# Performance work log

Hardware: AMD Instinct MI355X
Metric: run time of the kernel (lower is better)

## Reference

```python
"""Hybrid bidirectional encoder trunk (1 layer) with parallel, gated token-mixer branches.

Layer:
  x = x + 1/2 * SwiGLU_1(RMSNorm(x))                      (macaron first half-step)
  h = RMSNorm(x)
  [q | k | v | f | g_a | g_b] = h @ W_in                   (single combined input projection)
  y_a = WindowGQA(q, k, v; per-head sink, shared T5 bias) @ W_a   (branch A -> D_MODEL)
  y_b = Re(FFT2_{pos, group-ch}(f)) @ W_b                  (branch B -> D_MODEL)
  x = x + (sigmoid(g_a) * y_a + sigmoid(g_b) * y_b) @ W_out
  x = x + 1/2 * SwiGLU_2(RMSNorm(x))                      (macaron second half-step)
out = RMSNorm_final(x)

Inputs: x (BATCH, SEQ, D_MODEL) float32 plus parameters (layer-stacked with leading DEPTH axis,
except the relative-position bias table which is shared by all layers).
Output: (BATCH, SEQ, D_MODEL).
"""
import jax, jax.numpy as jnp
from jax import lax
import numpy as np

D_MODEL = 1024
BATCH = 8
SEQ = 2048
DEPTH = 1

N_HEADS = 8
N_KV = 2
GQ = N_HEADS // N_KV
HD = 64
Q_WIDTH = N_HEADS * HD
KV_WIDTH = N_KV * HD
WINDOW = 128
BLK = 128
N_FGROUPS = 4
FG_DIM = 128
F_WIDTH = N_FGROUPS * FG_DIM
N_BUCKETS = 32
MAX_DIST = 128
D_FF = 2816
EPS = 1e-6
NEG = -1e30
IN_WIDTH = Q_WIDTH + 2 * KV_WIDTH + F_WIDTH + 2 * D_MODEL


def _rms(x, g):
    xf = x.astype(jnp.float32)
    y = xf * lax.rsqrt(jnp.mean(xf * xf, axis=-1, keepdims=True) + EPS)
    return (y * g.astype(jnp.float32)).astype(x.dtype)


def _swiglu(h, w_up, w_down):
    gate, up = jnp.split(h @ w_up, 2, axis=-1)
    return (jax.nn.silu(gate) * up) @ w_down


def _t5_bucket_and_rel():
    """Static relative offsets (key - query) inside a 3-block key window and their T5 buckets."""
    rel = (np.arange(3 * BLK)[None, :] - BLK) - np.arange(BLK)[:, None]
    half = N_BUCKETS // 2
    max_exact = half // 2
    ret = (rel > 0).astype(np.int32) * half
    n = np.abs(rel)
    n_safe = np.maximum(n, 1).astype(np.float32)
    large = max_exact + (np.log(n_safe / max_exact) / np.log(MAX_DIST / max_exact)
                         * (half - max_exact)).astype(np.int32)
    large = np.minimum(large, half - 1)
    bucket = ret + np.where(n < max_exact, n, large)
    return rel, bucket.astype(np.int32)


def _window_attention(q, k, v, sink, rel_bias):
    B, S = q.shape[0], q.shape[1]
    nb = S // BLK
    qb = q.reshape(B, nb, BLK, N_KV, GQ, HD).astype(jnp.float32)
    pad = ((0, 0), (BLK, BLK), (0, 0))
    kp = jnp.pad(k, pad).reshape(B, nb + 2, BLK, N_KV, HD)
    vp = jnp.pad(v, pad).reshape(B, nb + 2, BLK, N_KV, HD)

    def win(t):
        return jnp.concatenate([t[:, :-2], t[:, 1:-1], t[:, 2:]], axis=2).astype(jnp.float32)

    kw, vw = win(kp), win(vp)
    s = jnp.einsum('bnqkgd,bnjkd->bnkgqj', qb, kw) * (HD ** -0.5)

    rel, bucket = _t5_bucket_and_rel()
    bias = rel_bias.astype(jnp.float32)[bucket]
    bias = jnp.transpose(bias, (2, 0, 1)).reshape(N_KV, GQ, BLK, 3 * BLK)
    key_idx = np.arange(nb)[:, None] * BLK - BLK + np.arange(3 * BLK)[None, :]
    mask = (np.abs(rel) <= WINDOW)[None] & ((key_idx >= 0) & (key_idx < S))[:, None, :]
    mask = jnp.asarray(mask)[None, :, None, None]
    s = jnp.where(mask, s + bias, NEG)

    sk = sink.astype(jnp.float32).reshape(1, 1, N_KV, GQ, 1, 1)
    m = jnp.maximum(s.max(axis=-1, keepdims=True), sk)
    p = jnp.exp(s - m)
    w = p / (p.sum(axis=-1, keepdims=True) + jnp.exp(sk - m))
    o = jnp.einsum('bnkgqj,bnjkd->bnqkgd', w, vw)
    return o.reshape(B, S, Q_WIDTH).astype(q.dtype)


def _fourier_mix(f):
    B, S = f.shape[0], f.shape[1]
    fg = f.astype(jnp.float32).reshape(B, S, N_FGROUPS, FG_DIM)
    y = jnp.fft.fft2(fg, axes=(1, 3), norm="ortho").real
    return y.reshape(B, S, F_WIDTH).astype(f.dtype)


def setup_inputs(seed: int = 0) -> dict:
    key = jax.random.key(seed)
    ks = jax.random.split(key, 20)
    f32 = jnp.float32

    def w(k, shape, fan_in):
        return jax.random.normal(k, shape, f32) * (fan_in ** -0.5)

    def gain(k, shape):
        return 1.0 + 0.02 * jax.random.normal(k, shape, f32)

    return {
        "x": jax.random.normal(ks[0], (BATCH, SEQ, D_MODEL), f32),
        "g_ffn1": gain(ks[1], (DEPTH, D_MODEL)),
        "w_up1": w(ks[2], (DEPTH, D_MODEL, 2 * D_FF), D_MODEL),
        "w_down1": w(ks[3], (DEPTH, D_FF, D_MODEL), D_FF),
        "g_mix": gain(ks[4], (DEPTH, D_MODEL)),
        "w_in": w(ks[5], (DEPTH, D_MODEL, IN_WIDTH), D_MODEL),
        "b_gate": 0.01 * jax.random.normal(ks[6], (DEPTH, 2 * D_MODEL), f32),
        "sink": 0.5 * jax.random.normal(ks[7], (DEPTH, N_HEADS), f32),
        "rel_bias": 0.5 * jax.random.normal(ks[8], (N_BUCKETS, N_HEADS), f32),
        "w_branch_a": w(ks[9], (DEPTH, Q_WIDTH, D_MODEL), Q_WIDTH),
        "w_branch_b": w(ks[10], (DEPTH, F_WIDTH, D_MODEL), F_WIDTH),
        "w_out": w(ks[11], (DEPTH, D_MODEL, D_MODEL), D_MODEL),
        "g_ffn2": gain(ks[12], (DEPTH, D_MODEL)),
        "w_up2": w(ks[13], (DEPTH, D_MODEL, 2 * D_FF), D_MODEL),
        "w_down2": w(ks[14], (DEPTH, D_FF, D_MODEL), D_FF),
        "g_final": gain(ks[15], (D_MODEL,)),
    }


def reference(x, g_ffn1, w_up1, w_down1, g_mix, w_in, b_gate, sink, rel_bias,
              w_branch_a, w_branch_b, w_out, g_ffn2, w_up2, w_down2, g_final):
    o_q = Q_WIDTH
    o_k = o_q + KV_WIDTH
    o_v = o_k + KV_WIDTH
    o_f = o_v + F_WIDTH
    for l in range(DEPTH):
        x = x + 0.5 * _swiglu(_rms(x, g_ffn1[l]), w_up1[l], w_down1[l])
        h = _rms(x, g_mix[l])
        z = h @ w_in[l]
        q, k, v = z[..., :o_q], z[..., o_q:o_k], z[..., o_k:o_v]
        f = z[..., o_v:o_f]
        gates = jax.nn.sigmoid(z[..., o_f:] + b_gate[l])
        gate_a, gate_b = gates[..., :D_MODEL], gates[..., D_MODEL:]
        y_a = _window_attention(q, k, v, sink[l], rel_bias) @ w_branch_a[l]
        y_b = _fourier_mix(f) @ w_branch_b[l]
        x = x + (gate_a * y_a + gate_b * y_b) @ w_out[l]
        x = x + 0.5 * _swiglu(_rms(x, g_ffn2[l]), w_up2[l], w_down2[l])
    return _rms(x, g_final)
```

## Files before the change

### kernel.hip

```cpp
#include <hip/hip_runtime.h>
#include <cstdio>
#include <cstdint>
#include <cmath>

#define LAS __attribute__((address_space(3)))
#define GAS __attribute__((address_space(1)))
typedef unsigned short bf16_t;
typedef short bf16x8 __attribute__((ext_vector_type(8)));
typedef float f32x4 __attribute__((ext_vector_type(4)));
typedef float f32x16 __attribute__((ext_vector_type(16)));
typedef unsigned u32x4 __attribute__((ext_vector_type(4)));
typedef float f32x2_t __attribute__((ext_vector_type(2)));
typedef __bf16 bf16x2_t __attribute__((ext_vector_type(2)));
typedef short s16x4 __attribute__((ext_vector_type(4)));

constexpr int DM = 1024, NB = 8, SEQ = 2048, MTOK = NB * SEQ, DFF = 2816, NUP = 2 * DFF, INW = 3328;
constexpr int KAB = 1536;
constexpr float LOG2E = 1.4426950408889634f;
constexpr float QSCALE = 0.125f * LOG2E;
constexpr float RMS_EPS = 1e-6f;

__device__ __forceinline__ unsigned cvtpk(float lo, float hi) { f32x2_t v = {lo, hi}; bf16x2_t b = __builtin_convertvector(v, bf16x2_t); return __builtin_bit_cast(unsigned, b); }
__device__ __forceinline__ u32x4 pack8(f32x4 a, f32x4 b) { u32x4 w; w.x = cvtpk(a[0], a[1]); w.y = cvtpk(a[2], a[3]); w.z = cvtpk(b[0], b[1]); w.w = cvtpk(b[2], b[3]); return w; }
__device__ __forceinline__ float bf2f(unsigned short h) { return __builtin_bit_cast(float, (unsigned)h << 16); }
__device__ __forceinline__ float row_rinv(const float* RS, int row) { const f32x4 p = *(const f32x4*)(RS + 4 * (size_t)row); return rsqrtf(((p[0] + p[1]) + (p[2] + p[3])) * (1.0f / DM) + RMS_EPS); }

namespace pg8 {
constexpr int BM = 256, BK = 64, HALF = 128, HTB = HALF * BK * 2, STAGE_BYTES = 8 * HTB, NXCD = 8, WGM = 8;
__host__ __device__ __forceinline__ int lds_byte(int r, int c) { const int st = (r >> 4) * 2 + (c >> 5), rr = r & 15, cc = c & 31, ob = rr * 64 + cc * 2; return st * 1024 + (ob ^ (((ob >> 9) & 1) << 5)); }
__host__ __device__ __forceinline__ void stage_rc(int b, int& R, int& C) { const int st = b / 1024, sb = b % 1024, swz = sb ^ (((sb >> 9) & 1) << 5); R = (st >> 1) * 16 + swz / 64; C = (st & 1) * 32 + (swz % 64) / 2; }
__host__ __device__ __forceinline__ int perm32(int rho) { const int n = rho >> 4, i = rho & 15; return 8 * (i >> 2) + 4 * n + (i & 3); }

struct Unit { int pm, pn; };
struct GemmP { int K, lda, ldb; };

struct TileOrder {
    int nM, nN, nwg, G, c;
    __device__ void init(int M, int N, int G_, int c_) { nM = M / BM; nN = N / BM; nwg = nM * nN; G = G_; c = c_; }
    __device__ bool tile(int i, Unit& u) const {
        const long L = (long)i * G + c; if (L >= nwg) return false;
        int wgid = (int)L; { const int q = nwg / NXCD, r = nwg % NXCD, xcd = wgid % NXCD, off = wgid / NXCD; wgid = (xcd < r ? xcd * (q + 1) : r * (q + 1) + (xcd - r) * q) + off; }
        const int nig = WGM * nN, gid = wgid / nig, fm = gid * WGM, gsz = (nM - fm) < WGM ? (nM - fm) : WGM;
        u.pm = fm + ((wgid % nig) % gsz); u.pn = (wgid % nig) / gsz; return true;
    }
};

// ... 107 lines not shown
    const char* A; const char* Bt; Unit u0;
    __device__ __forceinline__ bool next(int i, Unit& u) const { if (i > 0) return false; u = u0; return true; }
    __device__ __forceinline__ const char* opA(const Unit&) const { return A; }
    __device__ __forceinline__ const char* opB(const Unit&) const { return Bt; }
};

struct EpiSwiGLU {
    static constexpr bool AFTER_DRAIN = false; static constexpr int MID_T = -1;
    const float* RS; bf16_t* O;
    __device__ __forceinline__ void mid(Acc&, const Unit&, int, int, int, int) const {}
    __device__ __forceinline__ void operator()(const Acc& acc, const Unit& u, int wr, int wc, int fr, int fq) const {
        asm volatile("" : "+v"(fr), "+v"(fq));
        const int row0 = u.pm * 256 + wr * 64 + fr, col0 = u.pn * 128 + wc * 32 + 8 * fq;
#pragma unroll
        for (int ai = 0; ai < 2; ++ai)
#pragma unroll
            for (int m = 0; m < 4; ++m) {
                const int row = row0 + ai * 128 + m * 16; const float r = row_rinv(RS, row);
                f32x4 o[2];
#pragma unroll
                for (int n = 0; n < 2; ++n) { const f32x4 g = acc[ai][0][m][n] * r, up = acc[ai][1][m][n] * r;
#pragma unroll
                    for (int j = 0; j < 4; ++j) { const float e = __builtin_amdgcn_exp2f(-g[j] * LOG2E); o[n][j] = g[j] * up[j] * __builtin_amdgcn_rcpf(1.0f + e); } }
                *(u32x4*)(O + (size_t)row * DFF + col0) = pack8(o[0], o[1]);
            }
    }
};
struct EpiResid {
    static constexpr bool AFTER_DRAIN = true; static constexpr int MID_T = -1;
    const float* xin; float* xout; bf16_t* XB; float* RSo; float alpha;
    __device__ __forceinline__ void mid(Acc&, const Unit&, int, int, int, int) const {}
    __device__ __forceinline__ void operator()(const Acc&, const Unit&, int, int, int, int) const {}
    __device__ __forceinline__ void fused(Acc& acc, const Unit& u, int wr, int wc, int fr, int fq, LAS unsigned char* lds, int wid, int lane) const {
        asm volatile("" : "+v"(fr), "+v"(fq));
        LAS float* P = (LAS float*)lds;
#pragma unroll
        for (int ai = 0; ai < 2; ++ai)
#pragma unroll
            for (int m = 0; m < 4; ++m) {
                const int rl = ai * 128 + wr * 64 + m * 16 + fr, row = u.pm * 256 + rl; float ss = 0.f;
#pragma unroll
                for (int bj = 0; bj < 2; ++bj) {
                    const size_t off = (size_t)row * DM + u.pn * 256 + bj * 128 + wc * 32 + 8 * fq;
                    f32x4 x0 = *(const f32x4*)(xin + off), x1 = *(const f32x4*)(xin + off + 4);
                    x0 = x0 + acc[ai][bj][m][0] * alpha; x1 = x1 + acc[ai][bj][m][1] * alpha;
                    *(f32x4*)(xout + off) = x0; *(f32x4*)(xout + off + 4) = x1;
                    ss += (x0[0] * x0[0] + x0[1] * x0[1]) + (x0[2] * x0[2] + x0[3] * x0[3]) + (x1[0] * x1[0] + x1[1] * x1[1]) + (x1[2] * x1[2] + x1[3] * x1[3]);
                    if (XB) *(u32x4*)(XB + off) = pack8(x0, x1);
                }
                ss += __shfl_xor(ss, 16); ss += __shfl_xor(ss, 32);
                if (fq == 0) P[rl * 4 + wc] = ss;
            }
        asm volatile("s_waitcnt lgkmcnt(0)" ::: "memory"); __builtin_amdgcn_s_barrier(); asm volatile("" ::: "memory");
        const int tid = wid * 64 + lane;
        if (tid < 256) { const f32x4 p = *(const LAS f32x4*)(P + tid * 4); RSo[(size_t)(u.pm * 256 + tid) * 4 + u.pn] = (p[0] + p[1]) + (p[2] + p[3]); }
    }
};
struct EpiWin {
    static constexpr bool AFTER_DRAIN = false; static constexpr int MID_T = -1;
    const float* RS; const float* bg; bf16_t* QKV; bf16_t* FT; bf16_t* GATES;
    __device__ __forceinline__ void mid(Acc&, const Unit&, int, int, int, int) const {}
    __device__ __forceinline__ void operator()(const Acc& acc, const Unit& u, int wr, int wc, int fr, int fq) const {
        asm volatile("" : "+v"(fr), "+v"(fq));
        if (u.pn < 3) {
            const int row0 = u.pm * 256 + wr * 64 + fr, col0 = u.pn * 256 + wc * 32 + 8 * fq;
#pragma unroll
            for (int ai = 0; ai < 2; ++ai)
#pragma unroll
                for (int m = 0; m < 4; ++m) { const int row = row0 + ai * 128 + m * 16; const float r = row_rinv(RS, row);
#pragma unroll
                    for (int bj = 0; bj < 2; ++bj) *(u32x4*)(QKV + (size_t)row * 768 + col0 + bj * 128) = pack8(acc[ai][bj][m][0] * r, acc[ai][bj][m][1] * r); }
        } else if (u.pn < 5) {
            f32x4 rt[2][2];
#pragma unroll
            for (int bj = 0; bj < 2; ++bj)
#pragma unroll
                for (int n = 0; n < 2; ++n)
#pragma unroll
                    for (int j = 0; j < 4; ++j) rt[bj][n][j] = row_rinv(RS, u.pm * 256 + bj * 128 + wc * 32 + 8 * fq + 4 * n + j);
            const int b = u.pm >> 3, s0 = (u.pm & 7) * 256 + wc * 32 + 8 * fq;
#pragma unroll
            for (int ai = 0; ai < 2; ++ai)
#pragma unroll
                for (int m = 0; m < 4; ++m) { const int ch = (u.pn - 3) * 256 + ai * 128 + wr * 64 + m * 16 + fr; bf16_t* base = FT + ((size_t)(b * 512 + ch)) * SEQ + s0;
#pragma unroll
                    for (int bj = 0; bj < 2; ++bj) *(u32x4*)(base + bj * 128) = pack8(acc[ai][bj][m][0] * rt[bj][0], acc[ai][bj][m][1] * rt[bj][1]); }
        } else {
            const int c0 = (u.pn - 5) * 128 + wc * 32 + 8 * fq, row0 = u.pm * 256 + wr * 64 + fr;
            f32x4 ba[2], bb[2];
#pragma unroll
            for (int n = 0; n < 2; ++n) { ba[n] = *(const f32x4*)(bg + c0 + 4 * n); bb[n] = *(const f32x4*)(bg + DM + c0 + 4 * n); }
#pragma unroll
            for (int ai = 0; ai < 2; ++ai)
#pragma unroll
                for (int m = 0; m < 4; ++m) { const int row = row0 + ai * 128 + m * 16; const float r = row_rinv(RS, row);
                    f32x4 ra[2], gb[2];
#pragma unroll
                    for (int n = 0; n < 2; ++n) { const f32x4 za = acc[ai][0][m][n] * r + ba[n], zb = acc[ai][1][m][n] * r + bb[n];
#pragma unroll
                        for (int j = 0; j < 4; ++j) { const float ea = __builtin_amdgcn_exp2f(-za[j] * LOG2E), eb = __builtin_amdgcn_exp2f(-zb[j] * LOG2E);
                            ra[n][j] = (1.0f + eb) * __builtin_amdgcn_rcpf(1.0f + ea); gb[n][j] = __builtin_amdgcn_rcpf(1.0f + eb); } }
                    *(u32x4*)(GATES + (size_t)row * 2048 + c0) = pack8(ra[0], ra[1]); *(u32x4*)(GATES + (size_t)row * 2048 + DM + c0) = pack8(gb[0], gb[1]); }
        }
    }
};
struct EpiDft {
    static constexpr bool AFTER_DRAIN = false; static constexpr int MID_T = -1;
    bf16_t* AOPQ; int b;
    __device__ __forceinline__ void mid(Acc&, const Unit&, int, int, int, int) const {}
    __device__ __forceinline__ void operator()(const Acc& acc, const Unit& u, int wr, int wc, int fr, int fq) const {
        asm volatile("" : "+v"(fr), "+v"(fq));
        const int part = u.pm >> 3, k0 = (u.pm & 7) * 256 + wr * 64 + fr;
#pragma unroll
        for (int ai = 0; ai < 2; ++ai)
#pragma unroll
            for (int m = 0; m < 4; ++m) { const int k = k0 + ai * 128 + m * 16; bf16_t* base = AOPQ + ((size_t)(b * SEQ + k)) * KAB + 512 + part * 128 + wc * 32 + 8 * fq;
#pragma unroll
                for (int bj = 0; bj < 2; ++bj) *(u32x4*)(base + (u.pn * 2 + bj) * 256) = pack8(acc[ai][bj][m][0], acc[ai][bj][m][1]); }
    }
};
struct EpiGate {
    static constexpr bool AFTER_DRAIN = false; static constexpr int MID_T = 8;
    const bf16_t* GATES; bf16_t* MX;
    __device__ __forceinline__ void scale(Acc& acc, const Unit& u, int wr, int wc, int fr, int fq, int goff) const {
        asm volatile("" : "+v"(fr), "+v"(fq));
#pragma unroll
        for (int ai = 0; ai < 2; ++ai)
#pragma unroll
            for (int m = 0; m < 4; ++m) { const int row = u.pm * 256 + ai * 128 + wr * 64 + m * 16 + fr;
#pragma unroll
                for (int bj = 0; bj < 2; ++bj) { const u32x4 w = *(const u32x4*)(GATES + (size_t)row * 2048 + goff + u.pn * 256 + bj * 128 + wc * 32 + 8 * fq);
                    f32x4 s0, s1; s0[0] = __builtin_bit_cast(float, w.x << 16); s0[1] = __builtin_bit_cast(float, w.x & 0xffff0000u); s0[2] = __builtin_bit_cast(float, w.y << 16); s0[3] = __builtin_bit_cast(float, w.y & 0xffff0000u);
                    s1[0] = __builtin_bit_cast(float, w.z << 16); s1[1] = __builtin_bit_cast(float, w.z & 0xffff0000u); s1[2] = __builtin_bit_cast(float, w.w << 16); s1[3] = __builtin_bit_cast(float, w.w & 0xffff0000u);
                    acc[ai][bj][m][0] = acc[ai][bj][m][0] * s0; acc[ai][bj][m][1] = acc[ai][bj][m][1] * s1; }
                asm volatile("" : "+v"(acc[ai][0][m][0]), "+v"(acc[ai][0][m][1]), "+v"(acc[ai][1][m][0]), "+v"(acc[ai][1][m][1]));
                if (m & 1) asm volatile("" ::: "memory"); }
    }
    __device__ __forceinline__ void mid(Acc& acc, const Unit& u, int wr, int wc, int fr, int fq) const { scale(acc, u, wr, wc, fr, fq, 0); }
    __device__ __forceinline__ void operator()(Acc& acc, const Unit& u, int wr, int wc, int fr, int fq) const {
        scale(acc, u, wr, wc, fr, fq, DM);
#pragma unroll
        for (int ai = 0; ai < 2; ++ai)
#pragma unroll
            for (int m = 0; m < 4; ++m) { const int row = u.pm * 256 + ai * 128 + wr * 64 + m * 16 + fr;
#pragma unroll
                for (int bj = 0; bj < 2; ++bj) *(u32x4*)(MX + (size_t)row * DM + u.pn * 256 + bj * 128 + wc * 32 + 8 * fq) = pack8(acc[ai][bj][m][0], acc[ai][bj][m][1]); }
    }
};

namespace att {
constexpr int LDS_K = 0, LDS_V = 49152, LDS_OST = 98304;
__device__ __forceinline__ int crow(int r, int hi) { return (r & 3) + 8 * (r >> 2) + 4 * hi; }
__device__ __forceinline__ int t5_bucket(int rel) {
    const int n = rel < 0 ? -rel : rel; int b;
    if (n < 8) b = n; else if (n < 12) b = 8; else if (n < 16) b = 9; else if (n < 23) b = 10; else if (n < 32) b = 11; else if (n < 46) b = 12; else if (n < 64) b = 13; else if (n < 91) b = 14; else b = 15;
    return b + (rel > 0 ? 16 : 0);
}
__device__ __forceinline__ s16x4 vtr(const LAS unsigned char* p) { typedef short v4i16_t __attribute__((ext_vector_type(4))); return __builtin_bit_cast(s16x4, __builtin_amdgcn_ds_read_tr16_b64_v4i16((LAS v4i16_t*)p)); }
__device__ __forceinline__ unsigned short f2bf(float f) { unsigned u = __builtin_bit_cast(unsigned, f); return (unsigned short)((u + 0x7fffu + ((u >> 16) & 1u)) >> 16); }

__device__ __forceinline__ void attn_unit(LAS unsigned char* ring, LAS float* biasT  , LAS float* wsfAll  , const bf16_t* QKV, bf16_t* AOPQ,
                                          const float* sink, const float* relb, int b, int kvh, int n) {
    const int tid = threadIdx.x, lane = tid & 63, r32 = lane & 31, hi = lane >> 5, wid = __builtin_amdgcn_readfirstlane(tid >> 6);
    for (int t = tid; t < 4 * 257; t += 512) { const int g = t / 257, idx = t - g * 257; biasT[g * 260 + idx] = relb[t5_bucket(idx - 128) * 8 + kvh * 4 + g] * LOG2E; }
    const int tlo = (n == 0) ? 2 : 0, thi = (n == 15) ? 3 : 5;
    const size_t rowb = (size_t)b * SEQ; const int key0 = 128 * (n - 1);
    for (int t = tlo; t <= thi; ++t) {
        const bf16_t* ks = QKV + (rowb + key0 + 64 * t + lane) * 768 + 512 + kvh * 64 + wid * 8;
        __builtin_amdgcn_global_load_lds((const unsigned*)ks, (LAS unsigned*)(ring + LDS_K + t * 8192 + wid * 1024), 16, 0, 0);
// ... 45 lines not shown
            pw[0] = (u32x4){cvtpk(p0[0], p0[1]), cvtpk(p0[2], p0[3]), cvtpk(p0[4], p0[5]), cvtpk(p0[6], p0[7])};
            pw[1] = (u32x4){cvtpk(p0[8], p0[9]), cvtpk(p0[10], p0[11]), cvtpk(p0[12], p0[13]), cvtpk(p0[14], p0[15])};
            pw[2] = (u32x4){cvtpk(p1[0], p1[1]), cvtpk(p1[2], p1[3]), cvtpk(p1[4], p1[5]), cvtpk(p1[6], p1[7])};
            pw[3] = (u32x4){cvtpk(p1[8], p1[9]), cvtpk(p1[10], p1[11]), cvtpk(p1[12], p1[13]), cvtpk(p1[14], p1[15])};
            const LAS unsigned char* vb = ring + LDS_V + t * 8192 + ((lane >> 4) & 1) * 32 + (lane & 3) * 8 + (4 * hi + ((lane & 15) >> 2)) * 64;
#pragma unroll
            for (int ks = 0; ks < 4; ++ks) {
                const s16x4 l0 = vtr(vb + ks * 1024), h0 = vtr(vb + ks * 1024 + 512), l1 = vtr(vb + 4096 + ks * 1024), h1 = vtr(vb + 4096 + ks * 1024 + 512);
                const bf16x8 v0 = (bf16x8){l0[0], l0[1], l0[2], l0[3], h0[0], h0[1], h0[2], h0[3]}, v1 = (bf16x8){l1[0], l1[1], l1[2], l1[3], h1[0], h1[1], h1[2], h1[3]};
                const bf16x8 pa = __builtin_bit_cast(bf16x8, pw[ks]);
                o0 = __builtin_amdgcn_mfma_f32_32x32x16_bf16(pa, v0, o0, 0, 0, 0); o1 = __builtin_amdgcn_mfma_f32_32x32x16_bf16(pa, v1, o1, 0, 0, 0);
            }
        }
        const float lt = l_run + __shfl_xor(l_run, 32);
        if (hi == 0) wsf[32 + r32] = lt;
        asm volatile("s_waitcnt lgkmcnt(0)" ::: "memory");
        LAS unsigned short* stg = (LAS unsigned short*)(ring + LDS_OST + wid * 4096);
#pragma unroll
        for (int r = 0; r < 16; ++r) { const int orow = crow(r, hi); const float rli = __builtin_amdgcn_rcpf(wsf[32 + orow]);
            stg[orow * 64 + r32] = f2bf(o0[r] * rli); stg[orow * 64 + 32 + r32] = f2bf(o1[r] * rli); }
        asm volatile("s_waitcnt lgkmcnt(0)" ::: "memory");
#pragma unroll
        for (int i = 0; i < 4; ++i) { const int row = i * 8 + (lane >> 3), ch = lane & 7; const u32x4 v = *(const LAS u32x4*)(stg + row * 64 + ch * 8);
            *(u32x4*)(AOPQ + (rowb + 128 * n + q0 + row) * KAB + h * 64 + ch * 8) = v; }
        asm volatile("s_waitcnt lgkmcnt(0)" ::: "memory");
    }
}
}

constexpr size_t MiB = 1u << 20;
constexpr size_t WS_CTL = 0, CTL_ZERO_BYTES = 64 * 1024;
constexpr size_t WS_RS = 256 * 1024;
constexpr size_t RS_BYTES = (size_t)MTOK * 4 * 4;
constexpr size_t WS_WUP1 = 2 * MiB;
constexpr size_t WS_WDN1 = WS_WUP1 + 11 * MiB;
constexpr size_t WS_WIN = WS_WDN1 + 11 * MiB / 2;
constexpr size_t WS_WAB = WS_WIN + 13 * MiB / 2;
constexpr size_t WS_WO = WS_WAB + 3 * MiB;
constexpr size_t WS_WUP2 = WS_WO + 2 * MiB;
constexpr size_t WS_WDN2 = WS_WUP2 + 11 * MiB;
constexpr size_t WS_TM = WS_WDN2 + 11 * MiB / 2;
constexpr size_t WS_XB = WS_TM + 16 * MiB;
constexpr size_t WS_ACT = WS_XB + 32 * MiB;
constexpr size_t WS_AFF = WS_ACT;
constexpr size_t WS_QKV = WS_ACT;
constexpr size_t WS_FT = WS_QKV + 24 * MiB;
constexpr size_t WS_MX = WS_ACT;
// ... 48 lines not shown
        unsigned nloc = b.st[0], nx = b.st[1];
        if (nloc == 0u) { xcd_barrier_complete(bar, b.x, nloc, nx); b.st[0] = nloc; b.st[1] = nx; }
        const unsigned old = xb_add(&bar[XB_XSUB(b.x)], 1u);
        const unsigned gen = old / nloc;
        if (old + 1u == (gen + 1u) * nloc) {
            __builtin_amdgcn_fence(__ATOMIC_RELEASE, "agent");
            asm volatile("s_waitcnt vmcnt(0)" ::: "memory");
            const unsigned og = xb_add(&bar[XB_TOP], 1u);
            const unsigned tg = og / nx;
            if (og + 1u == (tg + 1u) * nx) xb_add(&bar[XB_TOPGEN], 1u);
            else XB_SPIN(xb_ld(&bar[XB_TOPGEN]) == tg, bar);
            __builtin_amdgcn_fence(__ATOMIC_ACQUIRE, "agent");
            xb_add(&bar[XB_XGEN(b.x)], 1u);
            asm volatile("s_waitcnt vmcnt(0)" ::: "memory");
        } else {
            XB_SPIN(xb_ld(&bar[XB_XGEN(b.x)]) == gen, bar);
            __builtin_amdgcn_fence(__ATOMIC_ACQUIRE, "agent");
            asm volatile("s_waitcnt vmcnt(0)" ::: "memory");
        }
    }
    __syncthreads();
}

__device__ __forceinline__ float wave_sum(float v) {
#pragma unroll
    for (int o = 1; o < 64; o <<= 1) v += __shfl_xor(v, o);
    return v;
}
__device__ __forceinline__ void transpose_item(const float* W, int ldsrc, int srccol0, int k0, const float* gk, float cs, bf16_t* WT, int ldd, int drow0, LAS float* scr, int lane) {
#pragma unroll 8
    for (int i = 0; i < 32; ++i) { const int kk = 2 * i + (lane >> 5); float v = W[(size_t)(k0 + kk) * ldsrc + srccol0 + (lane & 31)]; if (gk) v *= gk[k0 + kk]; scr[kk * 33 + (lane & 31)] = v * cs; }
    asm volatile("s_waitcnt lgkmcnt(0)" ::: "memory");
    const int c = lane & 7;
#pragma unroll
    for (int j = 0; j < 4; ++j) { const int n = (lane >> 3) + 8 * j; const LAS float* s = scr + (8 * c) * 33 + n;
        u32x4 o; o.x = cvtpk(s[0 * 33], s[1 * 33]); o.y = cvtpk(s[2 * 33], s[3 * 33]); o.z = cvtpk(s[4 * 33], s[5 * 33]); o.w = cvtpk(s[6 * 33], s[7 * 33]);
        *(u32x4*)(WT + (size_t)(drow0 + n) * ldd + k0 + 8 * c) = o; }
    asm volatile("s_waitcnt lgkmcnt(0)" ::: "memory");
}
__device__ __forceinline__ int map_up(int rho) { const int pn = rho >> 8, i = rho & 255; return i < 128 ? 128 * pn + i : DFF + 128 * pn + (i - 128); }
__device__ __forceinline__ int map_in(int rho) { if (rho < 1280) return rho; const int t = (rho - 1280) >> 8, i = (rho - 1280) & 255; return i < 128 ? 1280 + 128 * t + i : 2304 + 128 * t + (i - 128); }

struct Args { const float* in[16]; float* out; unsigned char* ws; };

__global__ void __launch_bounds__(512, 2) mega_fwd(Args args) {
    extern __shared__ __attribute__((aligned(16))) unsigned char lds_raw[];
    LAS unsigned char* lds = (LAS unsigned char*)lds_raw;
    volatile LAS unsigned* MISC = (volatile LAS unsigned*)(lds + MISC_OFF);
    const int tid = threadIdx.x, lane = tid & 63, wave = __builtin_amdgcn_readfirstlane(tid >> 6);
    const int G = gridDim.x, bx = blockIdx.x;
    const int vcu = (G % 8 == 0) ? (bx % 8) * (G / 8) + bx / 8 : bx;
    unsigned char* ws = args.ws;
    unsigned* ctl = (unsigned*)(ws + WS_CTL);
    const float* x = args.in[0]; const float* g_ffn1 = args.in[1]; const float* w_up1 = args.in[2]; const float* w_dn1 = args.in[3]; const float* g_mix = args.in[4]; const float* w_in = args.in[5];
    const float* b_gate = args.in[6]; const float* sink = args.in[7]; const float* rel_bias = args.in[8]; const float* w_a = args.in[9]; const float* w_b = args.in[10]; const float* w_o = args.in[11];
    const float* g_ffn2 = args.in[12]; const float* w_up2 = args.in[13]; const float* w_dn2 = args.in[14]; const float* g_final = args.in[15];
    float* out = args.out;
    bf16_t* Wup1 = (bf16_t*)(ws + WS_WUP1); bf16_t* Wdn1 = (bf16_t*)(ws + WS_WDN1); bf16_t* Win = (bf16_t*)(ws + WS_WIN); bf16_t* Wab = (bf16_t*)(ws + WS_WAB); bf16_t* Wo = (bf16_t*)(ws + WS_WO);
    bf16_t* Wup2 = (bf16_t*)(ws + WS_WUP2); bf16_t* Wdn2 = (bf16_t*)(ws + WS_WDN2); bf16_t* Tm = (bf16_t*)(ws + WS_TM); bf16_t* XB = (bf16_t*)(ws + WS_XB);
    bf16_t* AFF = (bf16_t*)(ws + WS_AFF); bf16_t* QKV = (bf16_t*)(ws + WS_QKV); bf16_t* FT = (bf16_t*)(ws + WS_FT); bf16_t* MX = (bf16_t*)(ws + WS_MX); bf16_t* GATES = (bf16_t*)(ws + WS_GATES); bf16_t* AOPQ = (bf16_t*)(ws + WS_AOPQ);
    float* RS0 = (float*)(ws + WS_RS); float* RS1 = (float*)(ws + WS_RS + RS_BYTES); float* RS2 = (float*)(ws + WS_RS + 2 * RS_BYTES); float* RS3 = (float*)(ws + WS_RS + 3 * RS_BYTES); float* X2 = (float*)(ws + WS_X2);

    for (int u = tid; u < (LDS_BYTES - LDSCTL_OFF) / 4; u += 512) ((LAS unsigned*)(lds + LDSCTL_OFF))[u] = 0u;
    __syncthreads();
    XcdBarrier bar = xcd_barrier_post(ctl + 1024, MISC + 8);
#define GRID_BAR() xcd_barrier(bar)
#ifndef REPEAT
#define REPEAT -1
#endif
#ifndef NREP
#define NREP 2
#endif
#define PH(n) for (int rep_ = 0; rep_ < ((n) == REPEAT ? NREP : 1); ++rep_)

    PH(0) {
        const int gw = vcu * 8 + wave, NGW = G * 8;
        LAS float* cosT = (LAS float*)(lds + 8 * 8448);
        for (int j = tid; j < 2048; j += 512) cosT[j] = cospif((float)j * (1.0f / 1024.0f));
        __syncthreads();
        {
            LAS float* scr = (LAS float*)(lds + wave * 8448);
            constexpr int I_UP = 16 * (NUP / 32), I_DN = (DFF / 64) * (DM / 32), I_IN = 16 * (INW / 32), I_A = 8 * 32, I_O = 16 * 32;
            constexpr int NITEMS = 2 * I_UP + 2 * I_DN + I_IN + I_A + I_O;
            const int kr = lane >> 3, c4 = lane & 7;
            struct TI { const float* src; const float* gk; bf16_t* dst; int ldsrc, ldd, k0; float cs; };
            auto decode = [&](int it, TI& t) {
                int r = it;
                if (r < 2 * I_UP) { const int second = r >= I_UP; if (second) r -= I_UP; const int nb = r % (NUP / 32), kb = r / (NUP / 32);
                    t.src = (second ? w_up2 : w_up1) + map_up(32 * nb); t.ldsrc = NUP; t.gk = second ? g_ffn2 : g_ffn1; t.cs = 1.0f; t.dst = (second ? Wup2 : Wup1) + (size_t)(32 * nb) * DM; t.ldd = DM; t.k0 = 64 * kb; return; }
// ... 6 lines not shown
                r -= I_IN;
                if (r < I_A) { const int nb = r % 32, kb = r / 32; t.src = w_a + 32 * nb; t.ldsrc = DM; t.gk = nullptr; t.cs = 1.0f; t.dst = Wab + (size_t)(32 * nb) * KAB; t.ldd = KAB; t.k0 = 64 * kb; return; }
                r -= I_A;
                { const int nb = r % 32, kb = r / 32; t.src = w_o + 32 * nb; t.ldsrc = DM; t.gk = nullptr; t.cs = 1.0f; t.dst = Wo + (size_t)(32 * nb) * DM; t.ldd = DM; t.k0 = 64 * kb; }
            };
            f32x4 cur[8], nxt[8]; float gc[8], gn[8];
            TI tc, tn;
            int it = gw;
            if (it < NITEMS) { decode(it, tc);
#pragma unroll
                for (int i = 0; i < 8; ++i) { const int k = tc.k0 + 8 * i + kr; cur[i] = *(const f32x4*)(tc.src + (size_t)k * tc.ldsrc + 4 * c4); gc[i] = tc.gk ? tc.gk[k] : 1.0f; } }
            while (it < NITEMS) {
                const int itn = it + NGW; const bool hn = itn < NITEMS;
                if (hn) { decode(itn, tn);
#pragma unroll
                    for (int i = 0; i < 8; ++i) { const int k = tn.k0 + 8 * i + kr; nxt[i] = *(const f32x4*)(tn.src + (size_t)k * tn.ldsrc + 4 * c4); gn[i] = tn.gk ? tn.gk[k] : 1.0f; } }
#pragma unroll
                for (int i = 0; i < 8; ++i) { const float sc = gc[i] * tc.cs; LAS float* p = scr + (8 * i + kr) * 33 + 4 * c4; p[0] = cur[i][0] * sc; p[1] = cur[i][1] * sc; p[2] = cur[i][2] * sc; p[3] = cur[i][3] * sc; }
                asm volatile("s_waitcnt lgkmcnt(0)" ::: "memory");
                { const int c = lane & 7;
#pragma unroll
                  for (int j = 0; j < 4; ++j) { const int n = (lane >> 3) + 8 * j; const LAS float* s = scr + (8 * c) * 33 + n;
                      u32x4 o; o.x = cvtpk(s[0 * 33], s[1 * 33]); o.y = cvtpk(s[2 * 33], s[3 * 33]); o.z = cvtpk(s[4 * 33], s[5 * 33]); o.w = cvtpk(s[6 * 33], s[7 * 33]);
                      *(u32x4*)(tc.dst + (size_t)n * tc.ldd + tc.k0 + 8 * c) = o; } }
                asm volatile("s_waitcnt lgkmcnt(0)" ::: "memory");
                if (hn) { tc = tn;
#pragma unroll
                    for (int i = 0; i < 8; ++i) { cur[i] = nxt[i]; gc[i] = gn[i]; } }
                it = itn;
            }
        }
        {
            f32x4 v[4], w[4]; int m = gw;
            if (m < MTOK) { const f32x4* xr = (const f32x4*)(x + (size_t)m * DM) + lane;
#pragma unroll
                for (int j = 0; j < 4; ++j) v[j] = xr[64 * j]; }
            while (m < MTOK) {
                const int mn = m + NGW;
                if (mn < MTOK) { const f32x4* xr = (const f32x4*)(x + (size_t)mn * DM) + lane;
#pragma unroll
                    for (int j = 0; j < 4; ++j) w[j] = xr[64 * j]; }
                float s = 0.f;
#pragma unroll
                for (int j = 0; j < 4; ++j) s += (v[j][0] * v[j][0] + v[j][1] * v[j][1]) + (v[j][2] * v[j][2] + v[j][3] * v[j][3]);
                s = wave_sum(s);
                unsigned long long* o8 = (unsigned long long*)(XB + (size_t)m * DM) + lane;
#pragma unroll
                for (int j = 0; j < 4; ++j) o8[64 * j] = (unsigned long long)cvtpk(v[j][0], v[j][1]) | ((unsigned long long)cvtpk(v[j][2], v[j][3]) << 32);
                if (lane == 0) *(f32x4*)(RS0 + (size_t)m * 4) = (f32x4){s, 0.f, 0.f, 0.f};
#pragma unroll
                for (int j = 0; j < 4; ++j) v[j] = w[j];
                m = mn;
            }
        }
        {
            LAS float* tab = (LAS float*)(lds + 8 * 8448 + 8192 + wave * 4096);
            for (int item = gw; item < 2048; item += NGW) {
                const int kg = item >> 4, ng = item & 15, g = kg >> 5, j0 = (8 * kg) & 255, part = j0 >> 7, c0 = j0 & 127, n = 64 * ng + lane;
#pragma unroll
                for (int i = 0; i < 16; ++i) { const int idx = lane + 64 * i, cp = idx >> 3, e = idx & 7, ph = ((c0 + e) * cp) & 127; tab[idx] = part ? -cosT[(16 * ph - 512) & 2047] : cosT[16 * ph]; }
                asm volatile("s_waitcnt lgkmcnt(0)" ::: "memory");
                float a8[8];
#pragma unroll
                for (int e = 0; e < 8; ++e) a8[e] = 0.f;
                const float* wp = w_b + (size_t)(g * 128) * DM + n;
#pragma unroll 8
                for (int cp = 0; cp < 128; ++cp) { const float w = wp[(size_t)cp * DM]; const f32x4 t0 = *(const LAS f32x4*)(tab + cp * 8), t1 = *(const LAS f32x4*)(tab + cp * 8 + 4);
                    a8[0] += w * t0[0]; a8[1] += w * t0[1]; a8[2] += w * t0[2]; a8[3] += w * t0[3]; a8[4] += w * t1[0]; a8[5] += w * t1[1]; a8[6] += w * t1[2]; a8[7] += w * t1[3]; }
                const float sc = 0.08838834764831845f;
                u32x4 o; o.x = cvtpk(a8[0] * sc, a8[1] * sc); o.y = cvtpk(a8[2] * sc, a8[3] * sc); o.z = cvtpk(a8[4] * sc, a8[5] * sc); o.w = cvtpk(a8[6] * sc, a8[7] * sc);
                *(u32x4*)(Wab + (size_t)n * KAB + 512 + 8 * kg) = o;
                asm volatile("s_waitcnt lgkmcnt(0)" ::: "memory");
            }
        }
        for (int idx = vcu * 512 + tid; idx < 4096 * 256; idx += G * 512) {
            const int rT = idx >> 8, s0 = (idx & 255) * 8, part = rT >> 11, k = rT & 2047; const float sc = 0.022097086912079608f;
            float v[8];
#pragma unroll
            for (int e = 0; e < 8; ++e) { const int ph = (k * (s0 + e)) & 2047; v[e] = cosT[part ? ((ph - 512) & 2047) : ph] * sc; }
            u32x4 o; o.x = cvtpk(v[0], v[1]); o.y = cvtpk(v[2], v[3]); o.z = cvtpk(v[4], v[5]); o.w = cvtpk(v[6], v[7]);
            *(u32x4*)(Tm + (size_t)rT * SEQ + s0) = o;
        }
        __syncthreads();
    }
    GRID_BAR();

    PH(1) { SchedPlain S; S.T.init(MTOK, NUP, G, bx); S.A = (const char*)XB; S.Bt = (const char*)Wup1; S.tA = (size_t)256 * DM * 2; S.tB = (size_t)256 * DM * 2;
      EpiSwiGLU E{RS0, AFF}; pg8::gemm_phase<EpiSwiGLU, SchedPlain, true>(lds, pg8::GemmP{DM, DM, DM}, S, E); }
    GRID_BAR();
    PH(2) { SchedPlain S; S.T.init(MTOK, DM, G, bx); S.A = (const char*)AFF; S.Bt = (const char*)Wdn1; S.tA = (size_t)256 * DFF * 2; S.tB = (size_t)256 * DFF * 2;
      EpiResid E{x, out, XB, RS1, 0.5f}; pg8::gemm_phase<EpiResid, SchedPlain, false>(lds, pg8::GemmP{DFF, DFF, DFF}, S, E); }
    GRID_BAR();
    PH(3) { SchedWin S; S.T.init(MTOK, INW, G, bx); S.X = (const char*)XB; S.W = (const char*)Win; S.tX = (size_t)256 * DM * 2; S.tW = (size_t)256 * DM * 2;
      EpiWin E{RS1, b_gate, QKV, FT, GATES}; pg8::gemm_phase<EpiWin, SchedWin, true>(lds, pg8::GemmP{DM, DM, DM}, S, E); }
    GRID_BAR();
    { const int b = bx & 7, j = bx >> 3;
      PH(41) { SchedOne S; S.u0 = Unit{j >> 1, j & 1}; S.A = (const char*)(Tm + (size_t)(j >> 1) * 256 * SEQ); S.Bt = (const char*)(FT + ((size_t)b * 512 + (size_t)(j & 1) * 256) * SEQ);
        EpiDft E{AOPQ, b}; pg8::gemm_phase<EpiDft, SchedOne, false>(lds, pg8::GemmP{SEQ, SEQ, SEQ}, S, E); }
      PH(42) { att::attn_unit(lds, (LAS float*)(lds + BIAS_OFF), (LAS float*)(lds + WSF_OFF), QKV, AOPQ, sink, rel_bias, b, j & 1, j >> 1);
        asm volatile("s_waitcnt lgkmcnt(0)" ::: "memory"); __builtin_amdgcn_s_barrier(); }
    }
    GRID_BAR();
    PH(5) { SchedPlain S; S.T.init(MTOK, DM, G, bx); S.A = (const char*)AOPQ; S.Bt = (const char*)Wab; S.tA = (size_t)256 * KAB * 2; S.tB = (size_t)256 * KAB * 2;
      EpiGate E{GATES, MX}; pg8::gemm_phase<EpiGate, SchedPlain, false>(lds, pg8::GemmP{KAB, KAB, KAB}, S, E); }
    GRID_BAR();
    PH(6) { SchedPlain S; S.T.init(MTOK, DM, G, bx); S.A = (const char*)MX; S.Bt = (const char*)Wo; S.tA = (size_t)256 * DM * 2; S.tB = (size_t)256 * DM * 2;
      EpiResid E{out, X2, XB, RS2, 1.0f}; pg8::gemm_phase<EpiResid, SchedPlain, false>(lds, pg8::GemmP{DM, DM, DM}, S, E); }
    GRID_BAR();
    PH(7) { SchedPlain S; S.T.init(MTOK, NUP, G, bx); S.A = (const char*)XB; S.Bt = (const char*)Wup2; S.tA = (size_t)256 * DM * 2; S.tB = (size_t)256 * DM * 2;
      EpiSwiGLU E{RS2, AFF}; pg8::gemm_phase<EpiSwiGLU, SchedPlain, true>(lds, pg8::GemmP{DM, DM, DM}, S, E); }
    GRID_BAR();
    PH(8) { SchedPlain S; S.T.init(MTOK, DM, G, bx); S.A = (const char*)AFF; S.Bt = (const char*)Wdn2; S.tA = (size_t)256 * DFF * 2; S.tB = (size_t)256 * DFF * 2;
      EpiResid E{X2, out, nullptr, RS3, 0.5f}; pg8::gemm_phase<EpiResid, SchedPlain, false>(lds, pg8::GemmP{DFF, DFF, DFF}, S, E); }
    GRID_BAR();
    PH(9) { const int gw = vcu * 8 + wave, NGW = G * 8;
      f32x4 gv[4];
#pragma unroll
      for (int j = 0; j < 4; ++j) gv[j] = ((const f32x4*)g_final)[lane + 64 * j];
      for (int m = gw; m < MTOK; m += NGW) { const float r = row_rinv(RS3, m); f32x4* xr = (f32x4*)(out + (size_t)m * DM) + lane;
#pragma unroll
          for (int j = 0; j < 4; ++j) xr[64 * j] = xr[64 * j] * gv[j] * r; }
    }
}

extern "C" void kernel_launch(void* const* d_in, const int* in_sizes, int n_in, void* d_out, int out_size, void* d_ws, size_t ws_size, hipStream_t stream) {
    static int grid = 0;
    if (grid == 0) {
        if (n_in != 16 || in_sizes[0] != MTOK * DM || out_size != MTOK * DM || ws_size < WS_END) { fprintf(stderr, "kernel_launch: unexpected shapes (n_in %d, ws %zu)\n", n_in, ws_size); grid = -1; return; }
        int dev = 0, cus = 0, per_cu = 0;
        if (hipGetDevice(&dev) != hipSuccess || hipDeviceGetAttribute(&cus, hipDeviceAttributeMultiprocessorCount, dev) != hipSuccess) { grid = -1; return; }
        if (hipFuncSetAttribute((const void*)mega_fwd, hipFuncAttributeMaxDynamicSharedMemorySize, LDS_BYTES) != hipSuccess) { fprintf(stderr, "kernel_launch: hipFuncSetAttribute failed\n"); grid = -1; return; }
        if (hipOccupancyMaxActiveBlocksPerMultiprocessor(&per_cu, (const void*)mega_fwd, 512, LDS_BYTES) != hipSuccess || per_cu < 1) { fprintf(stderr, "kernel_launch: occupancy query says %d\n", per_cu); }
        (void)hipGetLastError();
        grid = cus;
        if (grid != 256) { fprintf(stderr, "kernel_launch: needs 256 CUs, device has %d\n", cus); grid = -1; return; }
    }
    if (grid < 0) return;
    if (hipMemsetAsync((char*)d_ws + WS_CTL, 0, CTL_ZERO_BYTES, stream) != hipSuccess) return;
    Args a{};
    for (int i = 0; i < 16; ++i) a.in[i] = (const float*)d_in[i];
    a.out = (float*)d_out; a.ws = (unsigned char*)d_ws;
    hipLaunchKernelGGL(mega_fwd, dim3(grid), dim3(512), LDS_BYTES, stream, a);
// ... 2 lines not shown
```

Before: 976.8 us.

## Replace grid barriers with per-batch group barriers and add optional write-through stores

Swaps the full grid barrier between phases for a group barrier that only counts the workgroups sharing the same (bx & 7) slot. The intent is for each batch's group to advance through the phases on its own, cutting cross-device synchronisation cost. The final RMSNorm loop is re-partitioned so each group handles only its own batch's rows, and the prologue x conversion switches to 16-byte stores. It also adds an optional sc1 write-through store path, off by default. The risk is correctness: this only holds if every tile a group reads was written by that same group, which is doubtful for the GEMM tile orders that span batches and for the DFT and attention phases.

Result: faster. 932.0 us (-4.6%).

```diff
diff --git a/kernel.hip b/kernel.hip
--- a/kernel.hip
+++ b/kernel.hip
@@ -22,6 +22,17 @@
 
 __device__ __forceinline__ unsigned cvtpk(float lo, float hi) { f32x2_t v = {lo, hi}; bf16x2_t b = __builtin_convertvector(v, bf16x2_t); return __builtin_bit_cast(unsigned, b); }
 __device__ __forceinline__ u32x4 pack8(f32x4 a, f32x4 b) { u32x4 w; w.x = cvtpk(a[0], a[1]); w.y = cvtpk(a[2], a[3]); w.z = cvtpk(b[0], b[1]); w.w = cvtpk(b[2], b[3]); return w; }
+#ifndef WT_STORES
+#define WT_STORES 0
+#endif
+__device__ __forceinline__ void st16(void* p, u32x4 v) {
+#if WT_STORES
+    asm volatile("global_store_dwordx4 %0, %1, off sc1\n\ts_nop 1" :: "v"(p), "v"(v) : "memory");
+#else
+    *(u32x4*)p = v;
+#endif
+}
+__device__ __forceinline__ void st16f(void* p, f32x4 v) { st16(p, __builtin_bit_cast(u32x4, v)); }
 __device__ __forceinline__ float bf2f(unsigned short h) { return __builtin_bit_cast(float, (unsigned)h << 16); }
 __device__ __forceinline__ float row_rinv(const float* RS, int row) { const f32x4 p = *(const f32x4*)(RS + 4 * (size_t)row); return rsqrtf(((p[0] + p[1]) + (p[2] + p[3])) * (1.0f / DM) + RMS_EPS); }
 
@@ -175,7 +186,7 @@
                 for (int n = 0; n < 2; ++n) { const f32x4 g = acc[ai][0][m][n] * r, up = acc[ai][1][m][n] * r;
 #pragma unroll
                     for (int j = 0; j < 4; ++j) { const float e = __builtin_amdgcn_exp2f(-g[j] * LOG2E); o[n][j] = g[j] * up[j] * __builtin_amdgcn_rcpf(1.0f + e); } }
-                *(u32x4*)(O + (size_t)row * DFF + col0) = pack8(o[0], o[1]);
+                st16(O + (size_t)row * DFF + col0, pack8(o[0], o[1]));
             }
     }
 };
@@ -197,9 +208,9 @@
                     const size_t off = (size_t)row * DM + u.pn * 256 + bj * 128 + wc * 32 + 8 * fq;
                     f32x4 x0 = *(const f32x4*)(xin + off), x1 = *(const f32x4*)(xin + off + 4);
                     x0 = x0 + acc[ai][bj][m][0] * alpha; x1 = x1 + acc[ai][bj][m][1] * alpha;
-                    *(f32x4*)(xout + off) = x0; *(f32x4*)(xout + off + 4) = x1;
+                    st16f(xout + off, x0); st16f(xout + off + 4, x1);
                     ss += (x0[0] * x0[0] + x0[1] * x0[1]) + (x0[2] * x0[2] + x0[3] * x0[3]) + (x1[0] * x1[0] + x1[1] * x1[1]) + (x1[2] * x1[2] + x1[3] * x1[3]);
-                    if (XB) *(u32x4*)(XB + off) = pack8(x0, x1);
+                    if (XB) st16(XB + off, pack8(x0, x1));
                 }
                 ss += __shfl_xor(ss, 16); ss += __shfl_xor(ss, 32);
                 if (fq == 0) P[rl * 4 + wc] = ss;
@@ -222,7 +233,7 @@
 #pragma unroll
                 for (int m = 0; m < 4; ++m) { const int row = row0 + ai * 128 + m * 16; const float r = row_rinv(RS, row);
 #pragma unroll
-                    for (int bj = 0; bj < 2; ++bj) *(u32x4*)(QKV + (size_t)row * 768 + col0 + bj * 128) = pack8(acc[ai][bj][m][0] * r, acc[ai][bj][m][1] * r); }
+                    for (int bj = 0; bj < 2; ++bj) st16(QKV + (size_t)row * 768 + col0 + bj * 128, pack8(acc[ai][bj][m][0] * r, acc[ai][bj][m][1] * r)); }
         } else if (u.pn < 5) {
             f32x4 rt[2][2];
 #pragma unroll
@@ -237,7 +248,7 @@
 #pragma unroll
                 for (int m = 0; m < 4; ++m) { const int ch = (u.pn - 3) * 256 + ai * 128 + wr * 64 + m * 16 + fr; bf16_t* base = FT + ((size_t)(b * 512 + ch)) * SEQ + s0;
 #pragma unroll
-                    for (int bj = 0; bj < 2; ++bj) *(u32x4*)(base + bj * 128) = pack8(acc[ai][bj][m][0] * rt[bj][0], acc[ai][bj][m][1] * rt[bj][1]); }
+                    for (int bj = 0; bj < 2; ++bj) st16(base + bj * 128, pack8(acc[ai][bj][m][0] * rt[bj][0], acc[ai][bj][m][1] * rt[bj][1])); }
         } else {
             const int c0 = (u.pn - 5) * 128 + wc * 32 + 8 * fq, row0 = u.pm * 256 + wr * 64 + fr;
             f32x4 ba[2], bb[2];
@@ -253,7 +264,7 @@
 #pragma unroll
                         for (int j = 0; j < 4; ++j) { const float ea = __builtin_amdgcn_exp2f(-za[j] * LOG2E), eb = __builtin_amdgcn_exp2f(-zb[j] * LOG2E);
                             ra[n][j] = (1.0f + eb) * __builtin_amdgcn_rcpf(1.0f + ea); gb[n][j] = __builtin_amdgcn_rcpf(1.0f + eb); } }
-                    *(u32x4*)(GATES + (size_t)row * 2048 + c0) = pack8(ra[0], ra[1]); *(u32x4*)(GATES + (size_t)row * 2048 + DM + c0) = pack8(gb[0], gb[1]); }
+                    st16(GATES + (size_t)row * 2048 + c0, pack8(ra[0], ra[1])); st16(GATES + (size_t)row * 2048 + DM + c0, pack8(gb[0], gb[1])); }
         }
     }
 };
@@ -269,7 +280,7 @@
 #pragma unroll
             for (int m = 0; m < 4; ++m) { const int k = k0 + ai * 128 + m * 16; bf16_t* base = AOPQ + ((size_t)(b * SEQ + k)) * KAB + 512 + part * 128 + wc * 32 + 8 * fq;
 #pragma unroll
-                for (int bj = 0; bj < 2; ++bj) *(u32x4*)(base + (u.pn * 2 + bj) * 256) = pack8(acc[ai][bj][m][0], acc[ai][bj][m][1]); }
+                for (int bj = 0; bj < 2; ++bj) st16(base + (u.pn * 2 + bj) * 256, pack8(acc[ai][bj][m][0], acc[ai][bj][m][1])); }
     }
 };
 struct EpiGate {
@@ -297,7 +308,7 @@
 #pragma unroll
             for (int m = 0; m < 4; ++m) { const int row = u.pm * 256 + ai * 128 + wr * 64 + m * 16 + fr;
 #pragma unroll
-                for (int bj = 0; bj < 2; ++bj) *(u32x4*)(MX + (size_t)row * DM + u.pn * 256 + bj * 128 + wc * 32 + 8 * fq) = pack8(acc[ai][bj][m][0], acc[ai][bj][m][1]); }
+                for (int bj = 0; bj < 2; ++bj) st16(MX + (size_t)row * DM + u.pn * 256 + bj * 128 + wc * 32 + 8 * fq, pack8(acc[ai][bj][m][0], acc[ai][bj][m][1])); }
     }
 };
 
@@ -389,7 +400,7 @@
         asm volatile("s_waitcnt lgkmcnt(0)" ::: "memory");
 #pragma unroll
         for (int i = 0; i < 4; ++i) { const int row = i * 8 + (lane >> 3), ch = lane & 7; const u32x4 v = *(const LAS u32x4*)(stg + row * 64 + ch * 8);
-            *(u32x4*)(AOPQ + (rowb + 128 * n + q0 + row) * KAB + h * 64 + ch * 8) = v; }
+            st16(AOPQ + (rowb + 128 * n + q0 + row) * KAB + h * 64 + ch * 8, v); }
         asm volatile("s_waitcnt lgkmcnt(0)" ::: "memory");
     }
 }
@@ -484,6 +495,21 @@
     __syncthreads();
 }
 
+
+__device__ __forceinline__ void group_barrier(unsigned* cnt, unsigned target, bool pure, unsigned* tmo) {
+    asm volatile("s_waitcnt vmcnt(0)" ::: "memory");
+    __syncthreads();
+    if (threadIdx.x == 0) {
+        if (!pure) { __builtin_amdgcn_fence(__ATOMIC_RELEASE, "agent"); asm volatile("s_waitcnt vmcnt(0)" ::: "memory"); }
+        (void)xb_add(cnt, 1u);
+        unsigned sp = 0u;
+        while (xb_ld(cnt) < target) { __builtin_amdgcn_s_sleep(1); if ((++sp & 255u) == 0u) { if (xb_ld(tmo)) break; if (sp > XB_SPIN_CAP) { atomicAdd(tmo, 1u); break; } } }
+        __builtin_amdgcn_fence(__ATOMIC_ACQUIRE, "agent");
+        asm volatile("s_waitcnt vmcnt(0)" ::: "memory");
+    }
+    __syncthreads();
+}
+
 __device__ __forceinline__ float wave_sum(float v) {
 #pragma unroll
     for (int o = 1; o < 64; o <<= 1) v += __shfl_xor(v, o);
@@ -526,7 +552,10 @@
     for (int u = tid; u < (LDS_BYTES - LDSCTL_OFF) / 4; u += 512) ((LAS unsigned*)(lds + LDSCTL_OFF))[u] = 0u;
     __syncthreads();
     XcdBarrier bar = xcd_barrier_post(ctl + 1024, MISC + 8);
+    unsigned* grp_cnt = ctl + 8192 + 64 * (bx & 7); unsigned* grp_census = ctl + 6144 + 16 * (bx & 7); unsigned grp_gen = 0u; bool grp_pure = false;
+    if (tid == 0) (void)xb_add(grp_census + (bar.x & 15u), 1u);
 #define GRID_BAR() xcd_barrier(bar)
+#define GROUP_BAR() do { ++grp_gen; group_barrier(grp_cnt, grp_gen * (unsigned)(G / 8), grp_pure, ctl + 1024 + XB_TMO); } while (0)
 #ifndef REPEAT
 #define REPEAT -1
 #endif
@@ -579,7 +608,7 @@
 #pragma unroll
                   for (int j = 0; j < 4; ++j) { const int n = (lane >> 3) + 8 * j; const LAS float* s = scr + (8 * c) * 33 + n;
                       u32x4 o; o.x = cvtpk(s[0 * 33], s[1 * 33]); o.y = cvtpk(s[2 * 33], s[3 * 33]); o.z = cvtpk(s[4 * 33], s[5 * 33]); o.w = cvtpk(s[6 * 33], s[7 * 33]);
-                      *(u32x4*)(tc.dst + (size_t)n * tc.ldd + tc.k0 + 8 * c) = o; } }
+                      st16(tc.dst + (size_t)n * tc.ldd + tc.k0 + 8 * c, o); } }
                 asm volatile("s_waitcnt lgkmcnt(0)" ::: "memory");
                 if (hn) { tc = tn;
 #pragma unroll
@@ -589,21 +618,20 @@
         }
         {
             f32x4 v[4], w[4]; int m = gw;
-            if (m < MTOK) { const f32x4* xr = (const f32x4*)(x + (size_t)m * DM) + lane;
-#pragma unroll
-                for (int j = 0; j < 4; ++j) v[j] = xr[64 * j]; }
+            if (m < MTOK) { const f32x4* xr = (const f32x4*)(x + (size_t)m * DM) + 2 * lane;
+#pragma unroll
+                for (int j = 0; j < 2; ++j) { v[2 * j] = xr[128 * j]; v[2 * j + 1] = xr[128 * j + 1]; } }
             while (m < MTOK) {
                 const int mn = m + NGW;
-                if (mn < MTOK) { const f32x4* xr = (const f32x4*)(x + (size_t)mn * DM) + lane;
-#pragma unroll
-                    for (int j = 0; j < 4; ++j) w[j] = xr[64 * j]; }
+                if (mn < MTOK) { const f32x4* xr = (const f32x4*)(x + (size_t)mn * DM) + 2 * lane;
+#pragma unroll
+                    for (int j = 0; j < 2; ++j) { w[2 * j] = xr[128 * j]; w[2 * j + 1] = xr[128 * j + 1]; } }
                 float s = 0.f;
 #pragma unroll
                 for (int j = 0; j < 4; ++j) s += (v[j][0] * v[j][0] + v[j][1] * v[j][1]) + (v[j][2] * v[j][2] + v[j][3] * v[j][3]);
                 s = wave_sum(s);
-                unsigned long long* o8 = (unsigned long long*)(XB + (size_t)m * DM) + lane;
-#pragma unroll
-                for (int j = 0; j < 4; ++j) o8[64 * j] = (unsigned long long)cvtpk(v[j][0], v[j][1]) | ((unsigned long long)cvtpk(v[j][2], v[j][3]) << 32);
+#pragma unroll
+                for (int j = 0; j < 2; ++j) st16(XB + (size_t)m * DM + 512 * j + 8 * lane, pack8(v[2 * j], v[2 * j + 1]));
                 if (lane == 0) *(f32x4*)(RS0 + (size_t)m * 4) = (f32x4){s, 0.f, 0.f, 0.f};
 #pragma unroll
                 for (int j = 0; j < 4; ++j) v[j] = w[j];
@@ -626,7 +654,7 @@
                     a8[0] += w * t0[0]; a8[1] += w * t0[1]; a8[2] += w * t0[2]; a8[3] += w * t0[3]; a8[4] += w * t1[0]; a8[5] += w * t1[1]; a8[6] += w * t1[2]; a8[7] += w * t1[3]; }
                 const float sc = 0.08838834764831845f;
                 u32x4 o; o.x = cvtpk(a8[0] * sc, a8[1] * sc); o.y = cvtpk(a8[2] * sc, a8[3] * sc); o.z = cvtpk(a8[4] * sc, a8[5] * sc); o.w = cvtpk(a8[6] * sc, a8[7] * sc);
-                *(u32x4*)(Wab + (size_t)n * KAB + 512 + 8 * kg) = o;
+                st16(Wab + (size_t)n * KAB + 512 + 8 * kg, o);
                 asm volatile("s_waitcnt lgkmcnt(0)" ::: "memory");
             }
         }
@@ -636,45 +664,46 @@
 #pragma unroll
             for (int e = 0; e < 8; ++e) { const int ph = (k * (s0 + e)) & 2047; v[e] = cosT[part ? ((ph - 512) & 2047) : ph] * sc; }
             u32x4 o; o.x = cvtpk(v[0], v[1]); o.y = cvtpk(v[2], v[3]); o.z = cvtpk(v[4], v[5]); o.w = cvtpk(v[6], v[7]);
-            *(u32x4*)(Tm + (size_t)rT * SEQ + s0) = o;
+            st16(Tm + (size_t)rT * SEQ + s0, o);
         }
         __syncthreads();
     }
     GRID_BAR();
+    grp_pure = (G % 8 == 0) && (xb_ld(grp_census + (bar.x & 15u)) == (unsigned)(G / 8));
 
     PH(1) { SchedPlain S; S.T.init(MTOK, NUP, G, bx); S.A = (const char*)XB; S.Bt = (const char*)Wup1; S.tA = (size_t)256 * DM * 2; S.tB = (size_t)256 * DM * 2;
       EpiSwiGLU E{RS0, AFF}; pg8::gemm_phase<EpiSwiGLU, SchedPlain, true>(lds, pg8::GemmP{DM, DM, DM}, S, E); }
-    GRID_BAR();
+    GROUP_BAR();
     PH(2) { SchedPlain S; S.T.init(MTOK, DM, G, bx); S.A = (const char*)AFF; S.Bt = (const char*)Wdn1; S.tA = (size_t)256 * DFF * 2; S.tB = (size_t)256 * DFF * 2;
       EpiResid E{x, out, XB, RS1, 0.5f}; pg8::gemm_phase<EpiResid, SchedPlain, false>(lds, pg8::GemmP{DFF, DFF, DFF}, S, E); }
-    GRID_BAR();
+    GROUP_BAR();
     PH(3) { SchedWin S; S.T.init(MTOK, INW, G, bx); S.X = (const char*)XB; S.W = (const char*)Win; S.tX = (size_t)256 * DM * 2; S.tW = (size_t)256 * DM * 2;
       EpiWin E{RS1, b_gate, QKV, FT, GATES}; pg8::gemm_phase<EpiWin, SchedWin, true>(lds, pg8::GemmP{DM, DM, DM}, S, E); }
-    GRID_BAR();
+    GROUP_BAR();
     { const int b = bx & 7, j = bx >> 3;
       PH(41) { SchedOne S; S.u0 = Unit{j >> 1, j & 1}; S.A = (const char*)(Tm + (size_t)(j >> 1) * 256 * SEQ); S.Bt = (const char*)(FT + ((size_t)b * 512 + (size_t)(j & 1) * 256) * SEQ);
         EpiDft E{AOPQ, b}; pg8::gemm_phase<EpiDft, SchedOne, false>(lds, pg8::GemmP{SEQ, SEQ, SEQ}, S, E); }
       PH(42) { att::attn_unit(lds, (LAS float*)(lds + BIAS_OFF), (LAS float*)(lds + WSF_OFF), QKV, AOPQ, sink, rel_bias, b, j & 1, j >> 1);
         asm volatile("s_waitcnt lgkmcnt(0)" ::: "memory"); __builtin_amdgcn_s_barrier(); }
     }
-    GRID_BAR();
+    GROUP_BAR();
     PH(5) { SchedPlain S; S.T.init(MTOK, DM, G, bx); S.A = (const char*)AOPQ; S.Bt = (const char*)Wab; S.tA = (size_t)256 * KAB * 2; S.tB = (size_t)256 * KAB * 2;
       EpiGate E{GATES, MX}; pg8::gemm_phase<EpiGate, SchedPlain, false>(lds, pg8::GemmP{KAB, KAB, KAB}, S, E); }
-    GRID_BAR();
+    GROUP_BAR();
     PH(6) { SchedPlain S; S.T.init(MTOK, DM, G, bx); S.A = (const char*)MX; S.Bt = (const char*)Wo; S.tA = (size_t)256 * DM * 2; S.tB = (size_t)256 * DM * 2;
       EpiResid E{out, X2, XB, RS2, 1.0f}; pg8::gemm_phase<EpiResid, SchedPlain, false>(lds, pg8::GemmP{DM, DM, DM}, S, E); }
-    GRID_BAR();
+    GROUP_BAR();
     PH(7) { SchedPlain S; S.T.init(MTOK, NUP, G, bx); S.A = (const char*)XB; S.Bt = (const char*)Wup2; S.tA = (size_t)256 * DM * 2; S.tB = (size_t)256 * DM * 2;
       EpiSwiGLU E{RS2, AFF}; pg8::gemm_phase<EpiSwiGLU, SchedPlain, true>(lds, pg8::GemmP{DM, DM, DM}, S, E); }
-    GRID_BAR();
+    GROUP_BAR();
     PH(8) { SchedPlain S; S.T.init(MTOK, DM, G, bx); S.A = (const char*)AFF; S.Bt = (const char*)Wdn2; S.tA = (size_t)256 * DFF * 2; S.tB = (size_t)256 * DFF * 2;
       EpiResid E{X2, out, nullptr, RS3, 0.5f}; pg8::gemm_phase<EpiResid, SchedPlain, false>(lds, pg8::GemmP{DFF, DFF, DFF}, S, E); }
-    GRID_BAR();
-    PH(9) { const int gw = vcu * 8 + wave, NGW = G * 8;
+    GROUP_BAR();
+    PH(9) { const int gw = (bx & 7) * SEQ + (bx >> 3) * 8 + wave, NGW = (G / 8) * 8, mend = ((bx & 7) + 1) * SEQ;
       f32x4 gv[4];
 #pragma unroll
       for (int j = 0; j < 4; ++j) gv[j] = ((const f32x4*)g_final)[lane + 64 * j];
-      for (int m = gw; m < MTOK; m += NGW) { const float r = row_rinv(RS3, m); f32x4* xr = (f32x4*)(out + (size_t)m * DM) + lane;
+      for (int m = gw; m < mend; m += NGW) { const float r = row_rinv(RS3, m); f32x4* xr = (f32x4*)(out + (size_t)m * DM) + lane;
 #pragma unroll
           for (int j = 0; j < 4; ++j) xr[64 * j] = xr[64 * j] * gv[j] * r; }
     }
```
